# Kernel optimization log

Measured on AMD Instinct MI355X. Metric: run time of the kernel, lower is better.

Reference implementation:

```python
import jax
import jax.numpy as jnp
from jax import lax
import numpy as np

D_MODEL = 1024
BATCH = 4
SEQ = 4096
DEPTH = 2
DEC_BATCH = 16
DEC_SEQ = 64
PAST_LEN = 2048

CHUNK = 64
N_META = 16
RMS_EPS = 1e-6
N_HEADS = 8
HEAD_DIM = 64
ATTN_WIDTH = N_HEADS * HEAD_DIM
ROT_DIM = HEAD_DIM // 4
ROPE_THETA = 500000.0
IDX_HEADS = 4
IDX_DIM = 64
TOPK_MAX = 256
QBLOCK = 128
PAD_CHUNK = 2 ** 30
LRU_WIDTH = 512
LRU_BLOCKS = 8
LRU_BLOCK_DIM = LRU_WIDTH // LRU_BLOCKS
CONV_WIDTH = 4
LRU_C = 8.0
POOL_WIDTH = 512
POOL_WINDOWS = (2, 4, 8, 16)
POOL_GROUPS = 4
POOL_GROUP_DIM = POOL_WIDTH // POOL_GROUPS
POOL_HIST = 15
N_BRANCH = 3
BRANCH_WIDTH = 512
COL_SIZES = (ATTN_WIDTH, ATTN_WIDTH, ATTN_WIDTH, ATTN_WIDTH, IDX_HEADS * IDX_DIM, IDX_DIM, IDX_HEADS,
             LRU_WIDTH, LRU_WIDTH, POOL_WIDTH, POOL_WIDTH, N_BRANCH * D_MODEL)
N_IN = 4 * ATTN_WIDTH + IDX_HEADS * IDX_DIM + IDX_DIM + IDX_HEADS + 2 * LRU_WIDTH + 2 * POOL_WIDTH + N_BRANCH * D_MODEL


def rmsnorm(x, g):
    xf = x.astype(jnp.float32)
    y = xf * lax.rsqrt(jnp.mean(xf * xf, axis=-1, keepdims=True) + RMS_EPS) * g.astype(jnp.float32)
    return y.astype(x.dtype)


def rope(x, pos):
    half = ROT_DIM // 2
    inv = ROPE_THETA ** (-jnp.arange(0, ROT_DIM, 2, dtype=jnp.float32) / ROT_DIM)
    ang = pos.astype(jnp.float32)[:, None] * inv[None, :]
    cos = jnp.cos(ang)[None, :, None, :]
    sin = jnp.sin(ang)[None, :, None, :]
    xf = x.astype(jnp.float32)
    x1 = xf[..., :half]
    x2 = xf[..., half:ROT_DIM]
    out = jnp.concatenate([x1 * cos - x2 * sin, x2 * cos + x1 * sin, xf[..., ROT_DIM:]], axis=-1)
    return out.astype(x.dtype)


def sparse_attention(q, k, v, qi, ki, wi, q_chunk, k_chunk, topk):
    B, T = q.shape[0], q.shape[1]
    blk = min(QBLOCK, T)
    nb = -(-T // blk)
    pad = nb * blk - T

    def to_blocks(a):
        a = jnp.pad(a, [(0, 0), (0, pad)] + [(0, 0)] * (a.ndim - 2))
        return jnp.moveaxis(a.reshape((B, nb, blk) + a.shape[2:]), 1, 0)

    qc = jnp.pad(q_chunk, (0, pad), constant_values=PAD_CHUNK).reshape(nb, blk)
    scale = HEAD_DIM ** -0.5

    def block(args):
        qb, qib, wib, qcb = args
        s_idx = jax.nn.relu(jnp.einsum('bthd,bsd->bths', qib, ki))
        score = jnp.einsum('bth,bths->bts', wib, s_idx).astype(jnp.float32)
        ok = k_chunk[None, :] <= qcb[:, None]
        score = jnp.where(ok[None], score, -jnp.inf)
        top_val, top_idx = lax.top_k(score, topk)
        valid = jnp.isfinite(top_val)
        kg = jax.vmap(lambda kk, ii: kk[ii])(k, top_idx)
        vg = jax.vmap(lambda vv, ii: vv[ii])(v, top_idx)
        logits = jnp.einsum('bthd,btjhd->bthj', qb, kg).astype(jnp.float32) * scale
        logits = jnp.where(valid[:, :, None, :], logits, -jnp.inf)
        p = jax.nn.softmax(logits, axis=-1).astype(v.dtype)
        return jnp.einsum('bthj,btjhd->bthd', p, vg)

    out = lax.map(block, (to_blocks(q), to_blocks(qi), to_blocks(wi), qc))
    out = jnp.moveaxis(out, 0, 1).reshape((B, nb * blk) + out.shape[3:])
    return out[:, :T]


def rglru(xb, conv_st, h0, conv_w, conv_b, wa, ba, wx, bx, lam):
    B, T, W = xb.shape
    xp = jnp.concatenate([conv_st.astype(xb.dtype), xb], axis=1)
    xc = conv_b + xp[:, 0:T] * conv_w[0]
    for j in range(1, CONV_WIDTH):
        xc = xc + xp[:, j:j + T] * conv_w[j]
    xblk = xc.reshape(B, T, LRU_BLOCKS, LRU_BLOCK_DIM)
    r = jax.nn.sigmoid(jnp.einsum('btnc,ncd->btnd', xblk, wa).reshape(B, T, W) + ba)
    i = jax.nn.sigmoid(jnp.einsum('btnc,ncd->btnd', xblk, wx).reshape(B, T, W) + bx)
    log_a = -LRU_C * r.astype(jnp.float32) * jax.nn.softplus(-lam.astype(jnp.float32))
    a = jnp.exp(log_a)
    b = jnp.sqrt(-jnp.expm1(2.0 * log_a)) * (i * xc).astype(jnp.float32)
    b = b.at[:, 0].add(a[:, 0] * h0.astype(jnp.float32))

    def combine(e1, e2):
        a1, b1 = e1
        a2, b2 = e2
        return a1 * a2, a2 * b1 + b2

    _, h = lax.associative_scan(combine, (a, b), axis=1)
    return h.astype(xb.dtype), xp[:, -(CONV_WIDTH - 1):], h[:, -1].astype(xb.dtype)


def pool_mix(xc, pool_st, n_hist, pool_w, pool_scale):
    B, T, W = xc.shape
    xp = jnp.concatenate([pool_st.astype(xc.dtype), xc], axis=1).astype(jnp.float32)
    cs = jnp.concatenate([jnp.zeros((B, 1, W), jnp.float32), jnp.cumsum(xp, axis=1)], axis=1)
    t = jnp.arange(T)
    outs = []
    for g, w in enumerate(POOL_WINDOWS):
        sl = slice(g * POOL_GROUP_DIM, (g + 1) * POOL_GROUP_DIM)
        upper = cs[:, POOL_HIST + 1:POOL_HIST + 1 + T, sl]
        lower = cs[:, POOL_HIST + 1 - w:POOL_HIST + 1 - w + T, sl]
        cnt = jnp.minimum(w, t + 1 + n_hist).astype(jnp.float32)[None, :, None]
        outs.append((upper - lower) / cnt)
    pooled = jnp.concatenate(outs, axis=-1) - xp[:, POOL_HIST:]
    mixed = jnp.einsum('btgc,gcd->btgd', pooled.reshape(B, T, POOL_GROUPS, POOL_GROUP_DIM),
                       pool_w.astype(jnp.float32)).reshape(B, T, W) * pool_scale.astype(jnp.float32)
    return mixed.astype(xc.dtype), xp[:, -POOL_HIST:].astype(xc.dtype)


def mixer_layer(x, pos, q_chunk, k_chunk, topk, n_hist, k_past, v_past, ki_past, conv_st, lru_st, pool_st,
                norm_g, w_in, conv_w, conv_b, lru_wa, lru_ba, lru_wx, lru_bx, lru_lambda, pool_w, pool_scale,
                w_branch_out, w_out):
    B, T, _ = x.shape
    hn = rmsnorm(x, norm_g)
    proj = jnp.einsum('btd,dn->btn', hn, w_in)
    splits = np.cumsum(COL_SIZES)[:-1].tolist()
    q, k, v, ga, qi, ki, wi, xb, gb, xc, gc, gm = jnp.split(proj, splits, axis=-1)
    q = rope(q.reshape(B, T, N_HEADS, HEAD_DIM), pos)
    k = rope(k.reshape(B, T, N_HEADS, HEAD_DIM), pos)
    v = v.reshape(B, T, N_HEADS, HEAD_DIM)
    qi = rope(qi.reshape(B, T, IDX_HEADS, IDX_DIM), pos)
    ki = rope(ki[:, :, None, :], pos)[:, :, 0]
    k_all = jnp.concatenate([k_past.astype(k.dtype), k], axis=1)
    v_all = jnp.concatenate([v_past.astype(v.dtype), v], axis=1)
    ki_all = jnp.concatenate([ki_past.astype(ki.dtype), ki], axis=1)
    attn = sparse_attention(q, k_all, v_all, qi, ki_all, wi, q_chunk, k_chunk, topk).reshape(B, T, ATTN_WIDTH)
    y_a = attn * jax.nn.silu(ga)
    hb, conv_new, lru_new = rglru(xb, conv_st, lru_st, conv_w, conv_b, lru_wa, lru_ba, lru_wx, lru_bx, lru_lambda)
    y_b = hb * jax.nn.silu(gb)
    hc, pool_new = pool_mix(xc, pool_st, n_hist, pool_w, pool_scale)
    y_c = hc * jax.nn.silu(gc)
    branches = jnp.stack([y_a, y_b, y_c], axis=2)
    proj_b = jnp.einsum('btnc,ncd->btnd', branches, w_branch_out)
    gates = jax.nn.sigmoid(gm.reshape(B, T, N_BRANCH, D_MODEL))
    merged = jnp.sum(gates * proj_b, axis=2)
    out = x + jnp.einsum('btd,de->bte', merged, w_out)
    return out, (k, v, ki, conv_new, lru_new, pool_new)


def run_trunk(x, pos, q_chunk, k_chunk, topk, n_hist, k_past, v_past, ki_past, conv_st, lru_st, pool_st,
              norm_g, w_in, conv_w, conv_b, lru_wa, lru_ba, lru_wx, lru_bx, lru_lambda, pool_w, pool_scale,
              w_branch_out, w_out, final_norm_g):
    news = [[], [], [], [], [], []]
    for l in range(DEPTH):
        x, new = mixer_layer(x, pos, q_chunk, k_chunk, topk, n_hist, k_past[l], v_past[l], ki_past[l],
                             conv_st[l], lru_st[l], pool_st[l], norm_g[l], w_in[l], conv_w[l], conv_b[l],
                             lru_wa[l], lru_ba[l], lru_wx[l], lru_bx[l], lru_lambda[l], pool_w[l],
                             pool_scale[l], w_branch_out[l], w_out[l])
        for lst, arr in zip(news, new):
            lst.append(arr)
    y = rmsnorm(x, final_norm_g)
    k_n, v_n, ki_n, conv_n, lru_n, pool_n = [jnp.stack(lst) for lst in news]
    return y, k_n, v_n, ki_n, conv_n, lru_n, pool_n


def setup_inputs(seed: int = 0) -> dict:
    key = jax.random.key(seed)
    ks = jax.random.split(key, 24)
    f32 = jnp.float32
    nrm = lambda k, shape, s: jax.random.normal(k, shape, f32) * s
    u = jax.random.uniform(ks[16], (DEPTH, LRU_WIDTH), f32, minval=0.9, maxval=0.999)
    a0 = u ** (1.0 / LRU_C)
    lru_lambda = jnp.log(a0) - jnp.log1p(-a0)
    return {
        'x_prompt': nrm(ks[0], (BATCH, SEQ, D_MODEL), 1.0),
        'x_sample': nrm(ks[1], (DEC_BATCH, DEC_SEQ, D_MODEL), 1.0),
        'cache_k': nrm(ks[2], (DEPTH, DEC_BATCH, PAST_LEN, N_HEADS, HEAD_DIM), 1.0),
        'cache_v': nrm(ks[3], (DEPTH, DEC_BATCH, PAST_LEN, N_HEADS, HEAD_DIM), 1.0),
        'cache_kidx': nrm(ks[4], (DEPTH, DEC_BATCH, PAST_LEN, IDX_DIM), 1.0),
        'state_conv': nrm(ks[5], (DEPTH, DEC_BATCH, CONV_WIDTH - 1, LRU_WIDTH), 1.0),
        'state_lru': nrm(ks[6], (DEPTH, DEC_BATCH, LRU_WIDTH), 0.5),
        'state_pool': nrm(ks[7], (DEPTH, DEC_BATCH, POOL_HIST, POOL_WIDTH), 1.0),
        'meta_tokens': nrm(ks[8], (N_META, D_MODEL), 1.0),
        'norm_g': 1.0 + nrm(ks[9], (DEPTH, D_MODEL), 0.02),
        'w_in': nrm(ks[10], (DEPTH, D_MODEL, N_IN), D_MODEL ** -0.5),
        'conv_w': nrm(ks[11], (DEPTH, CONV_WIDTH, LRU_WIDTH), CONV_WIDTH ** -0.5),
        'conv_b': nrm(ks[12], (DEPTH, LRU_WIDTH), 0.01),
        'lru_wa': nrm(ks[13], (DEPTH, LRU_BLOCKS, LRU_BLOCK_DIM, LRU_BLOCK_DIM), LRU_BLOCK_DIM ** -0.5),
        'lru_ba': nrm(ks[14], (DEPTH, LRU_WIDTH), 0.01),
        'lru_wx': nrm(ks[15], (DEPTH, LRU_BLOCKS, LRU_BLOCK_DIM, LRU_BLOCK_DIM), LRU_BLOCK_DIM ** -0.5),
        'lru_bx': nrm(ks[17], (DEPTH, LRU_WIDTH), 0.01),
        'lru_lambda': lru_lambda,
        'pool_w': nrm(ks[18], (DEPTH, POOL_GROUPS, POOL_GROUP_DIM, POOL_GROUP_DIM), POOL_GROUP_DIM ** -0.5),
        'pool_scale': 1.0 + nrm(ks[19], (DEPTH, POOL_WIDTH), 0.02),
        'w_branch_out': nrm(ks[20], (DEPTH, N_BRANCH, BRANCH_WIDTH, D_MODEL), BRANCH_WIDTH ** -0.5),
        'w_out': nrm(ks[21], (DEPTH, D_MODEL, D_MODEL), D_MODEL ** -0.5),
        'final_norm_g': 1.0 + nrm(ks[22], (D_MODEL,), 0.02),
    }


def reference(x_prompt, x_sample, cache_k, cache_v, cache_kidx, state_conv, state_lru, state_pool,
              meta_tokens, norm_g, w_in, conv_w, conv_b, lru_wa, lru_ba, lru_wx, lru_bx, lru_lambda,
              pool_w, pool_scale, w_branch_out, w_out, final_norm_g):
    weights = (norm_g, w_in, conv_w, conv_b, lru_wa, lru_ba, lru_wx, lru_bx, lru_lambda, pool_w, pool_scale,
               w_branch_out, w_out, final_norm_g)
# ... rest of the reference not shown
```

## Files before the change

### kernel.hip

```cpp
#include <hip/hip_runtime.h>
#include <hip/hip_cooperative_groups.h>
#include <stdint.h>
#include <cstdio>
namespace cg = cooperative_groups;
#ifndef PROBE
#define PROBE 0
#endif

typedef unsigned short bfr;
typedef __attribute__((ext_vector_type(8))) short bf16x8;
typedef __attribute__((ext_vector_type(4))) float f32x4;
typedef __attribute__((ext_vector_type(2))) float f32x2;
typedef __attribute__((ext_vector_type(2))) __bf16 bf2_t;
#define DI __device__ __forceinline__
#define MFMA16(a, b, c) __builtin_amdgcn_mfma_f32_16x16x32_bf16((a), (b), (c), 0, 0, 0)

constexpr int DM = 1024;
constexpr int NB_P = 4, T_P = 4112, SEQ_P = 4096, NMETA = 16;
constexpr int NB_S = 16, T_S = 64, PAST = 2048, S_S = 2112;
constexpr int ROWS_P = NB_P * T_P;
constexpr int ROWS = ROWS_P + NB_S * T_S;
constexpr int MPAD = 17536;
constexpr int NIN = 7492, NPAD = 7552;
constexpr int KP_PAD = 4128;
// ... 92 lines not shown
  if (mapmode) sn = n < 2368 ? n : (n < 7488 ? n + 4 : (n < 7492 ? 2368 + (n - 7488) : -1));
  float v[16];
#pragma unroll
  for (int i = 0; i < 16; ++i) v[i] = sn >= 0 ? src[(long)(k0 + i * 4 + kk0) * sld + sn] : 0.f;
#pragma unroll
  for (int i = 0; i < 16; ++i) tile[(i * 4 + kk0) * 65 + nn] = v[i];
  __syncthreads();
#pragma unroll
  for (int i = 0; i < 16; ++i) {
    int nn2 = i * 4 + (tid >> 6), kk = tid & 63;
    dst[(long)(n0 + nn2) * dld + k0 + kk] = f2bf(tile[kk * 65 + nn2]);
  }
  __syncthreads();
}

DI void convert_cache(const Params& p, int layer, char*) {
  const int tid = get_tid();
  bfr* kbs = (bfr*)(p.ws + W_KBS);
  bfr* vts = (bfr*)(p.ws + W_VTS);
  bfr* kibs = (bfr*)(p.ws + W_KIBS);
  for (int it = blockIdx.x; it < NB_S * 32 * 8; it += gridDim.x) {
    int sb = it >> 8, r = it & 255, kt = r >> 3, nt = r & 7;
    tc_tile(p.cache_v + ((long)(layer * NB_S + sb) * PAST) * 512, 512, vts + (long)sb * 512 * S_S, S_S, kt * 64, nt * 64,
            (float*)smem, 0);
  }
  {
    const float4* src = (const float4*)(p.cache_k + (long)layer * NB_S * PAST * 512);
    const long n4 = (long)NB_S * PAST * 512 / 4;
    const long stride = (long)gridDim.x * 256;
    for (long i = (long)blockIdx.x * 256 + tid; i < n4; i += 4 * stride) {
      float4 v[4];
#pragma unroll
      for (int u = 0; u < 4; ++u) { const long ii = i + u * stride; v[u] = ii < n4 ? src[ii] : make_float4(0.f, 0.f, 0.f, 0.f); }
#pragma unroll
      for (int u = 0; u < 4; ++u) {
        const long ii = i + u * stride;
        if (ii < n4) {
          const long e = ii * 4;
          const int sb = (int)(e / ((long)PAST * 512));
          const long rem = e - (long)sb * PAST * 512;
          uint2 o; o.x = pack2(v[u].x, v[u].y); o.y = pack2(v[u].z, v[u].w);
          *(uint2*)(kbs + (long)sb * S_S * 512 + rem) = o;
        }
      }
    }
  }
  {
    const float4* src = (const float4*)(p.cache_kidx + (long)layer * NB_S * PAST * 64);
    const long n4 = (long)NB_S * PAST * 64 / 4;
    const long stride = (long)gridDim.x * 256;
    for (long i = (long)blockIdx.x * 256 + tid; i < n4; i += 4 * stride) {
      float4 v[4];
#pragma unroll
      for (int u = 0; u < 4; ++u) { const long ii = i + u * stride; v[u] = ii < n4 ? src[ii] : make_float4(0.f, 0.f, 0.f, 0.f); }
#pragma unroll
      for (int u = 0; u < 4; ++u) {
        const long ii = i + u * stride;
        if (ii < n4) {
          const long e = ii * 4;
          const int sb = (int)(e / ((long)PAST * 64));
          const long rem = e - (long)sb * PAST * 64;
          uint2 o; o.x = pack2(v[u].x, v[u].y); o.y = pack2(v[u].z, v[u].w);
          *(uint2*)(kibs + (long)sb * S_S * 64 + rem) = o;
        }
      }
    }
  }
}

DI void norm_phase(const Params& p, int mode) {
  const int tid = get_tid(), wid = __builtin_amdgcn_readfirstlane(tid >> 6), lane = tid & 63;
  float* xres = (float*)(p.ws + W_XRES);
  bfr* hn = (bfr*)(p.ws + W_HN);
  const float* g = mode == 0 ? p.norm_g : (mode == 1 ? p.norm_g + 1024 : p.final_g);
  for (int row = blockIdx.x * 4 + wid; row < ROWS; row += gridDim.x * 4) {
    int isP, sq, t;
    decode_row(row, isP, sq, t);
    const float* src;
    if (mode == 0) {
      if (isP) src = t < NMETA ? p.meta + (long)t * 1024 : p.x_prompt + ((long)sq * SEQ_P + t - NMETA) * 1024;
      else src = p.x_sample + (long)(row - ROWS_P) * 1024;
    } else src = xres + (long)row * 1024;
    float4 v[4];
    float ss = 0.f;
#pragma unroll
    for (int i = 0; i < 4; ++i) {
      v[i] = ((const float4*)src)[lane + i * 64];
      ss += v[i].x * v[i].x + v[i].y * v[i].y + v[i].z * v[i].z + v[i].w * v[i].w;
    }
#pragma unroll
    for (int o = 32; o >= 1; o >>= 1) ss += __shfl_xor(ss, o);
    const float inv = rsqrtf(ss * (1.f / 1024.f) + 1e-6f);
    float* dsty = nullptr;
    if (mode == 2) {
      if (isP) { if (t >= NMETA) dsty = p.out + O_YP + ((long)sq * SEQ_P + t - NMETA) * 1024; }
      else dsty = p.out + O_YS + (long)(row - ROWS_P) * 1024;
    }
#pragma unroll
    for (int i = 0; i < 4; ++i) {
      float4 gg = ((const float4*)g)[lane + i * 64];
      float4 y;
      y.x = v[i].x * inv * gg.x; y.y = v[i].y * inv * gg.y; y.z = v[i].z * inv * gg.z; y.w = v[i].w * inv * gg.w;
      if (mode == 0) ((float4*)(xres + (long)row * 1024))[lane + i * 64] = v[i];
      if (mode < 2) {
        uint2 o; o.x = pack2(y.x, y.y); o.y = pack2(y.z, y.w);
        *(uint2*)(hn + (long)row * 1024 + (lane + i * 64) * 4) = o;
      } else if (dsty) ((float4*)dsty)[lane + i * 64] = y;
    }
  }
}

DI void prep_phase(const Params& p, char*) {
  const int tid = get_tid();
  for (int it = blockIdx.x; it < 2 * 118 * 16; it += gridDim.x) {
    int l = it / (118 * 16), r = it % (118 * 16), nt = r / 16, kt = r % 16;
    tc_tile(p.w_in + (long)l * 1024 * NIN, NIN, (bfr*)(p.ws + W_WINT) + (long)l * NPAD * 1024, 1024, kt * 64, nt * 64,
            (float*)smem, 1);
  }
  for (int it = blockIdx.x; it < 6 * 16 * 8; it += gridDim.x) {
    int mtx = it / 128, r = it % 128, nt = r / 8, kt = r % 8;
    tc_tile(p.w_branch_out + (long)mtx * 512 * 1024, 1024, (bfr*)(p.ws + W_WBT) + (long)mtx * 1024 * 512, 512, kt * 64,
            nt * 64, (float*)smem, 0);
  }
  for (int it = blockIdx.x; it < 2 * 16 * 16; it += gridDim.x) {
    int l = it / 256, r = it % 256, nt = r / 16, kt = r % 16;
    tc_tile(p.w_out + (long)l * 1024 * 1024, 1024, (bfr*)(p.ws + W_WOT) + (long)l * 1024 * 1024, 1024, kt * 64, nt * 64,
            (float*)smem, 0);
  }
  for (int it = blockIdx.x; it < 32; it += gridDim.x) {
    int which = it >> 4, mtx = it & 15;
    tc_tile((which ? p.lru_wx : p.lru_wa) + (long)mtx * 4096, 64, (bfr*)(p.ws + (which ? W_WXT : W_WAT)) + (long)mtx * 4096,
            64, 0, 0, (float*)smem, 0);
  }
  for (int it = blockIdx.x; it < 32; it += gridDim.x) {
    int mtx = it >> 2, r = it & 3, nt = r >> 1, kt = r & 1;
    tc_tile(p.pool_w + (long)mtx * 16384, 128, (bfr*)(p.ws + W_PWT) + (long)mtx * 16384, 128, kt * 64, nt * 64,
            (float*)smem, 0);
  }
  {
    float2* rt = (float2*)(p.ws + W_ROPE);
    for (int e = blockIdx.x * 256 + tid; e < T_P * 8; e += gridDim.x * 256) {
      int pos = e >> 3, d = e & 7;
      float inv = powf(500000.f, -(float)d * 0.125f);
      float ang = (float)pos * inv;
      rt[e] = make_float2(cosf(ang), sinf(ang));
    }
  }
  convert_cache(p, 0, smem);
  norm_phase(p, 0);
}

template <int NF>
DI void gemm128(const bfr* A, int lda, const bfr* Bt, int ldb, int K, int brow, int bcol, char*, f32x4 (&acc)[4][NF],
             bool chained = false, bool first = true, int nbrow = -1, int nbcol = 0) {
  const int tid = get_tid(), wid = __builtin_amdgcn_readfirstlane(tid >> 6), lane = tid & 63, wr = wid >> 1, wc = wid & 1, fr = lane & 15, fq = lane >> 4;
  const int r0 = tid >> 3;
  const int cg = ((tid & 7) ^ (r0 & 7)) * 8;
  const bfr* ga = A + (long)(brow + r0) * lda + cg;
  const bfr* gb = Bt + (long)(bcol + r0) * ldb + cg;
  const long a32 = (long)32 * lda, b32 = (long)32 * ldb;
  const int nk = K / 64;
  auto stage = [&](int kt, int buf) {
    char* SA = smem + buf * 32768;
    char* SB = SA + 16384;
#pragma unroll
    for (int i = 0; i < 4; ++i)
      __builtin_amdgcn_global_load_lds((const unsigned*)(ga + i * a32 + kt * 64), (unsigned*)(SA + tid * 16 + i * 4096), 16, 0, 0);
#pragma unroll
    for (int i = 0; i < NF; ++i)
      __builtin_amdgcn_global_load_lds((const unsigned*)(gb + i * b32 + kt * 64), (unsigned*)(SB + tid * 16 + i * 4096), 16, 0, 0);
  };
  if (!chained || first) {
    asm volatile("s_waitcnt vmcnt(0)" ::: "memory");
    __syncthreads();
    stage(0, 0);
  }
  const unsigned lds0 = (unsigned)(size_t)smem;
  const unsigned sw0 = (unsigned)((fq ^ (fr & 7)) * 16), sw1 = (unsigned)(((4 + fq) ^ (fr & 7)) * 16);
  const unsigned arow = lds0 + (wr * 64 + fr) * 128, brw = lds0 + 16384 + (wc * NF * 16 + fr) * 128;
  for (int kt = 0; kt < nk; ++kt) {
    asm volatile("s_waitcnt vmcnt(0)" ::: "memory");
    __builtin_amdgcn_s_barrier();
    if (kt + 1 < nk) stage(kt + 1, (kt + 1) & 1);
    else if (chained && nbrow >= 0) {
      const bfr* na = A + (long)(nbrow + r0) * lda + cg;
      const bfr* nb = Bt + (long)(nbcol + r0) * ldb + cg;
#pragma unroll
      for (int i = 0; i < 4; ++i)
        __builtin_amdgcn_global_load_lds((const unsigned*)(na + i * a32), (unsigned*)(smem + tid * 16 + i * 4096), 16, 0, 0);
#pragma unroll
      for (int i = 0; i < NF; ++i)
        __builtin_amdgcn_global_load_lds((const unsigned*)(nb + i * b32), (unsigned*)(smem + 16384 + tid * 16 + i * 4096), 16, 0, 0);
    }
    const unsigned bo = (kt & 1) * 32768;
    bf16x8 af[2][4], bfg[2][4];
    if (NF == 4) {
      asm volatile(
          "ds_read_b128 %0, %16\n\tds_read_b128 %1, %16 offset:2048\n\tds_read_b128 %2, %16 offset:4096\n\tds_read_b128 %3, %16 offset:6144\n\t"
          "ds_read_b128 %4, %17\n\tds_read_b128 %5, %17 offset:2048\n\tds_read_b128 %6, %17 offset:4096\n\tds_read_b128 %7, %17 offset:6144\n\t"
          "ds_read_b128 %8, %18\n\tds_read_b128 %9, %18 offset:2048\n\tds_read_b128 %10, %18 offset:4096\n\tds_read_b128 %11, %18 offset:6144\n\t"
          "ds_read_b128 %12, %19\n\tds_read_b128 %13, %19 offset:2048\n\tds_read_b128 %14, %19 offset:4096\n\tds_read_b128 %15, %19 offset:6144\n\t"
          "s_waitcnt lgkmcnt(0)"
          : "=&v"(af[0][0]), "=&v"(af[0][1]), "=&v"(af[0][2]), "=&v"(af[0][3]), "=&v"(bfg[0][0]), "=&v"(bfg[0][1]), "=&v"(bfg[0][2]), "=&v"(bfg[0][3]),
            "=&v"(af[1][0]), "=&v"(af[1][1]), "=&v"(af[1][2]), "=&v"(af[1][3]), "=&v"(bfg[1][0]), "=&v"(bfg[1][1]), "=&v"(bfg[1][2]), "=&v"(bfg[1][3])
          : "v"(arow + sw0 + bo), "v"(brw + sw0 + bo), "v"(arow + sw1 + bo), "v"(brw + sw1 + bo)
          : "memory");
    } else {
      asm volatile(
          "ds_read_b128 %0, %12\n\tds_read_b128 %1, %12 offset:2048\n\tds_read_b128 %2, %12 offset:4096\n\tds_read_b128 %3, %12 offset:6144\n\t"
          "ds_read_b128 %4, %13\n\tds_read_b128 %5, %13 offset:2048\n\t"
          "ds_read_b128 %6, %14\n\tds_read_b128 %7, %14 offset:2048\n\tds_read_b128 %8, %14 offset:4096\n\tds_read_b128 %9, %14 offset:6144\n\t"
          "ds_read_b128 %10, %15\n\tds_read_b128 %11, %15 offset:2048\n\t"
          "s_waitcnt lgkmcnt(0)"
          : "=&v"(af[0][0]), "=&v"(af[0][1]), "=&v"(af[0][2]), "=&v"(af[0][3]), "=&v"(bfg[0][0]), "=&v"(bfg[0][1]),
            "=&v"(af[1][0]), "=&v"(af[1][1]), "=&v"(af[1][2]), "=&v"(af[1][3]), "=&v"(bfg[1][0]), "=&v"(bfg[1][1])
          : "v"(arow + sw0 + bo), "v"(brw + sw0 + bo), "v"(arow + sw1 + bo), "v"(brw + sw1 + bo)
          : "memory");
    }
#pragma unroll
    for (int ks = 0; ks < 2; ++ks)
#pragma unroll
      for (int m = 0; m < 4; ++m)
#pragma unroll
        for (int n = 0; n < NF; ++n) acc[m][n] = MFMA16(af[ks][m], bfg[ks][n], acc[m][n]);
  }
}

constexpr int EPI_PITCH = 64;
template <int REG>
DI void epi_region(const Params& p, int layer, f32x4 (&acc)[4][4], int rbase0, int rel, int lane, int wid) {
  const int fr = lane & 15, fq = lane >> 4;
  const float2* rt = (const float2*)(p.ws + W_ROPE);
  constexpr bool doRope = (REG == 0 || REG == 1 || REG == 4 || REG == 5);
  constexpr bool staged = (REG != 2 && REG != 11);
  bfr* img = (bfr*)(smem + 32768 + wid * (64 * EPI_PITCH * 2));
#pragma unroll
  for (int m = 0; m < 4; ++m) {
    const int rbase = rbase0 + m * 16 + fq * 4;
    const bool rowsValid = rbase < ROWS;
    int isP, sq, t0;
    decode_row(rowsValid ? rbase : 0, isP, sq, t0);
    if (doRope) {
      const int pos0 = isP ? t0 : PAST + t0;
#pragma unroll
      for (int j = 0; j < 4; ++j) {
        float v = acc[m][0][j];
        float pv = __shfl_xor(v, 8);
        float2 cs = rt[(pos0 + j) * 8 + (fr & 7)];
        acc[m][0][j] = (fr < 8) ? (v * cs.x - pv * cs.y) : (v * cs.x + pv * cs.y);
      }
    }
#pragma unroll
    for (int n = 0; n < 4; ++n) {
      const int col = rel + n * 16 + fr;
      if (REG == 2 && rowsValid) {
        uint2 pk; pk.x = pack2(acc[m][n][0], acc[m][n][1]); pk.y = pack2(acc[m][n][2], acc[m][n][3]);
        if (isP) *(uint2*)((bfr*)(p.ws + W_VTP) + ((long)sq * 512 + col) * KP_PAD + t0) = pk;
        else *(uint2*)((bfr*)(p.ws + W_VTS) + ((long)sq * 512 + col) * S_S + PAST + t0) = pk;
      }
#pragma unroll
      for (int j = 0; j < 4; ++j) {
        const float v = acc[m][n][j];
        const int row = rbase + j, t = t0 + j;
        if (rowsValid) {
          if (REG == 1) { if (isP) p.out[O_KP + ((long)(layer * NB_P + sq) * T_P + t) * 512 + col] = v; else p.out[O_KS + ((long)(layer * NB_S + sq) * T_S + t) * 512 + col] = v; }
          if (REG == 2) { if (isP) p.out[O_VP + ((long)(layer * NB_P + sq) * T_P + t) * 512 + col] = v; else p.out[O_VS + ((long)(layer * NB_S + sq) * T_S + t) * 512 + col] = v; }
          if (REG == 5) { if (isP) p.out[O_KIP + ((long)(layer * NB_P + sq) * T_P + t) * 64 + col] = v; else p.out[O_KIS + ((long)(layer * NB_S + sq) * T_S + t) * 64 + col] = v; }
          if (REG == 6) {
            if (isP) { if (t >= T_P - 3) p.out[O_CONVP + ((long)(layer * NB_P + sq) * 3 + (t - (T_P - 3))) * 512 + col] = v; }
            else { if (t >= T_S - 3) p.out[O_CONVS + ((long)(layer * NB_S + sq) * 3 + (t - (T_S - 3))) * 512 + col] = v; }
          }
          if (REG == 8) {
            if (isP) { if (t >= T_P - 15) p.out[O_POOLP + ((long)(layer * NB_P + sq) * 15 + (t - (T_P - 15))) * 512 + col] = v; }
            else { if (t >= T_S - 15) p.out[O_POOLS + ((long)(layer * NB_S + sq) * 15 + (t - (T_S - 15))) * 512 + col] = v; }
          }
          if (REG == 11) { if (col < 4) ((float*)(p.ws + W_WIB))[(long)row * 4 + col] = v; }
        }
        if (staged) {
          float y = v;
          if (REG == 3 || REG == 7 || REG == 9) y = silu(v);
          if (REG == 10) y = sigm(v);
          img[(m * 16 + fq * 4 + j) * EPI_PITCH + n * 16 + fr] = f2bf(y);
        }
      }
    }
  }
  if (staged) {
    asm volatile("s_waitcnt lgkmcnt(0)" ::: "memory");
#pragma unroll
    for (int it = 0; it < 8; ++it) {
      const int r = it * 8 + (lane >> 3), ch = lane & 7;
      const int row = rbase0 + r;
      if (row < ROWS) {
        int isP, sq, t;
        decode_row(row, isP, sq, t);
        bfr* dst;
        if (REG == 0) dst = (bfr*)(p.ws + W_QB) + (long)row * 512;
        else if (REG == 1) dst = isP ? (bfr*)(p.ws + W_KBP) + ((long)sq * KP_PAD + t) * 512 : (bfr*)(p.ws + W_KBS) + ((long)sq * S_S + PAST + t) * 512;
        else if (REG == 3) dst = (bfr*)(p.ws + W_GA) + (long)row * 512;
        else if (REG == 4) dst = (bfr*)(p.ws + W_QIB) + (long)row * 256;
        else if (REG == 5) dst = isP ? (bfr*)(p.ws + W_KIBP) + ((long)sq * KP_PAD + t) * 64 : (bfr*)(p.ws + W_KIBS) + ((long)sq * S_S + PAST + t) * 64;
        else if (REG == 6) dst = (bfr*)(p.ws + W_XBB) + (long)row * 512;
        else if (REG == 7) dst = (bfr*)(p.ws + W_GB) + (long)row * 512;
        else if (REG == 8) dst = (bfr*)(p.ws + W_XCB) + (long)row * 512;
        else if (REG == 9) dst = (bfr*)(p.ws + W_GC) + (long)row * 512;
        else dst = (bfr*)(p.ws + W_GM) + (long)row * 3072;
        const uint4 val = *(const uint4*)(img + r * EPI_PITCH + ch * 8);
        *(uint4*)(dst + rel + ch * 8) = val;
      }
    }
  }
}

DI void epi_inproj(const Params& p, int layer, f32x4 (&acc)[4][4], int brow, int bcol) {
  const int tid = get_tid(), wid = __builtin_amdgcn_readfirstlane(tid >> 6), lane = tid & 63, wr = wid >> 1, wc = wid & 1;
  const int c0 = bcol + wc * 64;
  const int rb = brow + wr * 64;
  asm volatile("s_waitcnt lgkmcnt(0)" ::: "memory");
  __builtin_amdgcn_s_barrier();
  if (c0 < C_K) epi_region<0>(p, layer, acc, rb, c0 - C_Q, lane, wid);
  else if (c0 < C_V) epi_region<1>(p, layer, acc, rb, c0 - C_K, lane, wid);
  else if (c0 < C_GA) epi_region<2>(p, layer, acc, rb, c0 - C_V, lane, wid);
  else if (c0 < C_QI) epi_region<3>(p, layer, acc, rb, c0 - C_GA, lane, wid);
  else if (c0 < C_KI) epi_region<4>(p, layer, acc, rb, c0 - C_QI, lane, wid);
  else if (c0 < C_XB) epi_region<5>(p, layer, acc, rb, c0 - C_KI, lane, wid);
  else if (c0 < C_GB) epi_region<6>(p, layer, acc, rb, c0 - C_XB, lane, wid);
  else if (c0 < C_XC) epi_region<7>(p, layer, acc, rb, c0 - C_GB, lane, wid);
  else if (c0 < C_GC) epi_region<8>(p, layer, acc, rb, c0 - C_XC, lane, wid);
  else if (c0 < C_GM) epi_region<9>(p, layer, acc, rb, c0 - C_GC, lane, wid);
  else if (c0 < C_WI) epi_region<10>(p, layer, acc, rb, c0 - C_GM, lane, wid);
  else epi_region<11>(p, layer, acc, rb, c0 - C_WI, lane, wid);
}

DI void phase_inproj(const Params& p, int layer, char*) {
  const bfr* A = (const bfr*)(p.ws + W_HN);
  const bfr* Bt = (const bfr*)(p.ws + W_WINT) + (long)layer * NPAD * 1024;
  constexpr int NTM = MPAD / 128, NTN = NPAD / 128;
  const int rank = sh_xinfo[0], nloc = sh_xinfo[1], ia = sh_xinfo[2], na = sh_xinfo[3];
  const int nbase = NTN / na, nrem = NTN % na;
  const int nn = nbase + (ia < nrem ? 1 : 0), n0 = ia * nbase + min(ia, nrem);
  const int target = (NTM * NTN + na - 1) / na;
  const int keep = min(NTM * nn, target);
  int poff = 0, stot = 0;
  for (int a = 0; a < na; ++a) {
    const int o = NTM * (nbase + (a < nrem ? 1 : 0)), kp = min(o, target);
    if (a < ia) poff += target - kp;
    stot += o - kp;
  }
  const int dend = min(poff + (target - keep), stot);
  const int kown = rank < keep ? (keep - rank + nloc - 1) / nloc : 0;
  auto get_tile = [&](int k, int& tm_, int& tn_) -> bool {
    if (k < kown) { const int i = rank + k * nloc; tm_ = i / nn; tn_ = n0 + (i - tm_ * nn); return true; }
    const int e = poff + rank + (k - kown) * nloc;
    if (e >= dend) return false;
    int accs = 0;
    for (int a = 0; a < na; ++a) {
      const int nna = nbase + (a < nrem ? 1 : 0), o = NTM * nna, kp = min(o, target), sp = o - kp;
      if (e < accs + sp) {
        const int i = kp + (e - accs);
        tm_ = i / nna;
        tn_ = a * nbase + min(a, nrem) + (i - tm_ * nna);
        return true;
      }
      accs += sp;
    }
    return false;
  };
  bool first = true;
  int tm = 0, tn = 0;
  bool have = get_tile(0, tm, tn);
#pragma unroll 1
  for (int k = 0; have; ++k) {
    int tm2 = 0, tn2 = 0;
    const bool nxt = get_tile(k + 1, tm2, tn2);
    const int nbr = nxt ? tm2 * 128 : -1, nbc = tn2 * 128;
    f32x4 acc[4][4];
#pragma unroll
    for (int m = 0; m < 4; ++m)
#pragma unroll
      for (int n = 0; n < 4; ++n) acc[m][n] = f32x4{0.f, 0.f, 0.f, 0.f};
    gemm128<4>(A, 1024, Bt, 1024, 1024, tm * 128, tn * 128, smem, acc, true, first, nbr, nbc);
    first = false;
    epi_inproj(p, layer, acc, tm * 128, tn * 128);
    tm = tm2; tn = tn2; have = nxt;
  }
}

DI void phase_merge(const Params& p, int layer, char*) {
  const int tid = get_tid(), wid = __builtin_amdgcn_readfirstlane(tid >> 6), lane = tid & 63, wr = wid >> 1, wc = wid & 1, fr = lane & 15, fq = lane >> 4;
  const bfr* gmb = (const bfr*)(p.ws + W_GM);
  bfr* merged = (bfr*)(p.ws + W_HN);
  constexpr int NTM = MPAD / 128, NTN = 8;
  for (int tile = blockIdx.x; tile < NTM * NTN; tile += gridDim.x) {
    int tn = tile / NTM, tm = tile % NTM;
    const int brow = tm * 128, bcol = tn * 128;
    unsigned tot[4][4][2];
#pragma unroll
    for (int m = 0; m < 4; ++m)
#pragma unroll
      for (int n = 0; n < 4; ++n) { tot[m][n][0] = 0u; tot[m][n][1] = 0u; }
#pragma unroll 1
    for (int br = 0; br < 3; ++br) {
      const bfr* A = (const bfr*)(p.ws + (br == 0 ? W_GA : (br == 1 ? W_GB : W_GC)));
      const bfr* Bt = (const bfr*)(p.ws + W_WBT) + (long)(layer * 3 + br) * 1024 * 512;
      f32x4 acc[4][4];
#pragma unroll
      for (int m = 0; m < 4; ++m)
#pragma unroll
        for (int n = 0; n < 4; ++n) acc[m][n] = f32x4{0.f, 0.f, 0.f, 0.f};
      gemm128<4>(A, 512, Bt, 512, 512, brow, bcol, smem, acc);
#pragma unroll
      for (int m = 0; m < 4; ++m) {
        const int row0 = brow + wr * 64 + m * 16 + fq * 4;
        if (row0 < ROWS) {
#pragma unroll
          for (int n = 0; n < 4; ++n) {
            const int col = bcol + wc * 64 + n * 16 + fr;
            const bfr* gp = gmb + (long)row0 * 3072 + br * 1024 + col;
            const float g0 = bf2f(gp[0]), g1 = bf2f(gp[3072]), g2 = bf2f(gp[2 * 3072]), g3 = bf2f(gp[3 * 3072]);
            const unsigned t0 = tot[m][n][0], t1 = tot[m][n][1];
            tot[m][n][0] = pack2(__uint_as_float(t0 << 16) + g0 * acc[m][n][0], __uint_as_float(t0 & 0xFFFF0000u) + g1 * acc[m][n][1]);
            tot[m][n][1] = pack2(__uint_as_float(t1 << 16) + g2 * acc[m][n][2], __uint_as_float(t1 & 0xFFFF0000u) + g3 * acc[m][n][3]);
          }
        }
      }
    }
#pragma unroll
    for (int m = 0; m < 4; ++m) {
      const int row0 = brow + wr * 64 + m * 16 + fq * 4;
      if (row0 < ROWS) {
#pragma unroll
        for (int n = 0; n < 4; ++n) {
          bfr* mp = merged + (long)row0 * 1024 + bcol + wc * 64 + n * 16 + fr;
          mp[0] = (bfr)(tot[m][n][0] & 0xFFFFu); mp[1024] = (bfr)(tot[m][n][0] >> 16);
          mp[2048] = (bfr)(tot[m][n][1] & 0xFFFFu); mp[3072] = (bfr)(tot[m][n][1] >> 16);
        }
      }
    }
  }
}

DI void phase_out(const Params& p, int layer, char*) {
  const int tid = get_tid(), wid = __builtin_amdgcn_readfirstlane(tid >> 6), lane = tid & 63, wr = wid >> 1, wc = wid & 1, fr = lane & 15, fq = lane >> 4;
  const bfr* A = (const bfr*)(p.ws + W_HN);
  const bfr* Bt = (const bfr*)(p.ws + W_WOT) + (long)layer * 1024 * 1024;
  float* xres = (float*)(p.ws + W_XRES);
  constexpr int NTM = MPAD / 128, NTN = 8;
  for (int tile = blockIdx.x; tile < NTM * NTN; tile += gridDim.x) {
    int tn = tile / NTM, tm = tile % NTM;
    const int brow = tm * 128, bcol = tn * 128;
    f32x4 acc[4][4];
#pragma unroll
    for (int m = 0; m < 4; ++m)
#pragma unroll
      for (int n = 0; n < 4; ++n) acc[m][n] = f32x4{0.f, 0.f, 0.f, 0.f};
    gemm128<4>(A, 1024, Bt, 1024, 1024, brow, bcol, smem, acc);
#pragma unroll
    for (int m = 0; m < 4; ++m)
#pragma unroll
      for (int j = 0; j < 4; ++j) {
        int row = brow + wr * 64 + m * 16 + fq * 4 + j;
        if (row < ROWS) {
#pragma unroll
          for (int n = 0; n < 4; ++n) xres[(long)row * 1024 + bcol + wc * 64 + n * 16 + fr] += acc[m][n][j];
        }
      }
  }
}

constexpr int SEL_QS = 2120;
DI void select_item(const Params& p, int isP, int sq, int c, int sub, char*) {
  const int tid = get_tid(), wid = __builtin_amdgcn_readfirstlane(tid >> 6), lane = tid & 63, fr = lane & 15, fq = lane >> 4;
  int T0, nadm, rowbase;
  const bfr* kib;
  if (isP) {
    if (c == 0) { T0 = 0; nadm = 16; } else { T0 = 16 + 64 * (c - 1) + 16 * sub; nadm = 16 + 64 * c; }
    rowbase = sq * T_P;
    kib = (const bfr*)(p.ws + W_KIBP) + (long)sq * KP_PAD * 64;
  } else {
    T0 = 16 * sub; nadm = S_S; rowbase = ROWS_P + sq * 64;
    kib = (const bfr*)(p.ws + W_KIBS) + (long)sq * S_S * 64;
  }
  unsigned* maskg = (unsigned*)(p.ws + W_MASK);
  const int nsteps = (nadm + 31) >> 5;
  if (nadm <= 256) {
    for (int e = tid; e < 16 * nsteps; e += 256) {
      int q = e / nsteps, s = e - q * nsteps;
      unsigned w = (s * 32 + 32 <= nadm) ? 0xFFFFFFFFu : 0xFFFFu;
      maskg[(long)(rowbase + T0 + q) * MW + s] = w;
    }
    return;
  }
  const int nkt = nadm >> 4;
  const int nmine = (nkt - wid + 3) >> 2;
  const int nregs = (nadm + 63) >> 6;
  const bfr* qib = (const bfr*)(p.ws + W_QIB);
  const float* wib = (const float*)(p.ws + W_WIB);
  unsigned* S = (unsigned*)smem;
#pragma unroll 1
  for (int g = 0; g < 4; ++g) {
    const int qrow = rowbase + T0 + g * 4;
    int koff = (wid * 16 + fr) * 64 + fq * 8;
    asm volatile("" : "+v"(koff));
    const bfr* kbase = kib + koff;
    int nm = nmine;
    asm volatile("" : "+v"(nm));
    nm = __builtin_amdgcn_readfirstlane(nm);
    const bfr* qp = qib + (long)(qrow + (fr >> 2)) * 256 + (fr & 3) * 64 + fq * 8;
    const bf16x8 a0 = *(const bf16x8*)qp;
    const bf16x8 a1 = *(const bf16x8*)(qp + 32);
    const float4 w = *(const float4*)(wib + (long)(qrow + fq) * 4);
    unsigned sc[65];
#pragma unroll
    for (int ch = 0; ch < 5; ++ch) {
      if (ch * 13 < nm) {
        bf16x8 b0[13], b1[13];
#pragma unroll
        for (int u = 0; u < 13; ++u) {
          const int ic = min(ch * 13 + u, nm - 1);
          const bfr* kp = kbase + (long)ic * 4096;
          b0[u] = *(const bf16x8*)kp;
          b1[u] = *(const bf16x8*)(kp + 32);
        }
#pragma unroll
        for (int u = 0; u < 13; ++u) {
          const int i = ch * 13 + u;
          f32x4 a = {0.f, 0.f, 0.f, 0.f};
          a = MFMA16(a0, b0[u], a);
          a = MFMA16(a1, b1[u], a);
          float s = w.x * fmaxf(a[0], 0.f) + w.y * fmaxf(a[1], 0.f) + w.z * fmaxf(a[2], 0.f) + w.w * fmaxf(a[3], 0.f);
          sc[i] = (i < nm) ? sortable(s) : 0u;
        }
      } else {
#pragma unroll
        for (int u = 0; u < 13; ++u) sc[ch * 13 + u] = 0u;
      }
      __builtin_amdgcn_sched_barrier(0);
    }
    unsigned v[65];
    __syncthreads();
#pragma unroll
    for (int i = 0; i < 33; ++i) S[fq * SEL_QS + (i * 4 + wid) * 16 + fr] = sc[i];
    __syncthreads();
#pragma unroll
    for (int j = 0; j < 33; ++j) v[j] = S[wid * SEL_QS + j * 64 + lane];
    if (nregs > 33) {
      __syncthreads();
#pragma unroll
      for (int i = 33; i < 65; ++i) S[fq * SEL_QS + (i * 4 + wid - 132) * 16 + fr] = sc[i];
      __syncthreads();
#pragma unroll
      for (int j = 0; j < 32; ++j) v[33 + j] = S[wid * SEL_QS + j * 64 + lane];
    } else {
#pragma unroll
      for (int j = 0; j < 32; ++j) v[33 + j] = 0u;
    }
    int nr = nregs;
    asm volatile("" : "+v"(nr));
    nr = __builtin_amdgcn_readfirstlane(nr);
    unsigned vmax = 0u;
#pragma unroll
    for (int r = 0; r < 65; ++r) vmax = max(vmax, v[r]);
#pragma unroll
    for (int o = 32; o >= 1; o >>= 1) vmax = max(vmax, (unsigned)__shfl_xor((int)vmax, o));
    vmax = __builtin_amdgcn_readfirstlane(vmax);
    unsigned thr = 0u;
    int exact = 0;
#pragma unroll 1
    for (int bit = 31; bit >= 0; --bit) {
      const unsigned cand = thr | (1u << bit);
      if (cand > vmax) continue;
      int cnt = 0;
#pragma unroll
      for (int ch = 0; ch < 5; ++ch) {
        if (ch * 13 < nr) {
#pragma unroll
          for (int u = 0; u < 13; ++u) cnt += __popcll(__ballot(v[ch * 13 + u] >= cand));
        }
      }
      if (cnt >= 256) {
        thr = cand;
        if (cnt == 256) { exact = 1; break; }
      }
    }
    if (exact) {
      unsigned mn = 0xFFFFFFFFu;
#pragma unroll
      for (int r = 0; r < 65; ++r) mn = min(mn, v[r] >= thr ? v[r] : 0xFFFFFFFFu);
#pragma unroll
      for (int o = 32; o >= 1; o >>= 1) mn = min(mn, (unsigned)__shfl_xor((int)mn, o));
      thr = __builtin_amdgcn_readfirstlane(mn);
    }
    int gt = 0, eq = 0;
#pragma unroll
    for (int r = 0; r < 65; ++r) {
      gt += __popcll(__ballot(v[r] > thr));
      eq += __popcll(__ballot(v[r] == thr));
    }
    const int need = 256 - gt;
    int idxcut = 0x7fffffff;
    if (eq != need) {
      int run = 0;
      bool done = false;
#pragma unroll
      for (int r = 0; r < 65; ++r) {
        if (!done) {
          unsigned long long m = __ballot(v[r] == thr);
          int pc = __popcll(m);
          if (run + pc >= need) {
            const int k = need - run;
            for (int t = 1; t < k; ++t) m &= m - 1ull;
            idxcut = r * 64 + (__ffsll((long long)m) - 1);
            done = true;
          } else run += pc;
        }
      }
    }
    unsigned* mrowp = maskg + (long)(qrow + wid) * MW;
#pragma unroll
// ... 742 lines not shown
```

Baseline: 3.031 ms.

## Chain merge/out GEMM tile prefetch and split tail tiles across blocks

The merge and output-projection phases now use chained gemm128 calls, so the first K-slice of the next tile (or the next branch's A/B operands, via new nA/nBt pointers) is prefetched into LDS while the current tile finishes. When the last wave of tiles would leave most blocks idle, the remaining 128x128 tiles are split into two 128x64 halves handled by twice as many blocks. This targets exposed load latency between tiles and tail imbalance. It adds complexity, and the prefetch into buffer 0 must stay consistent with the double-buffer parity.

```diff
diff --git a/kernel.hip b/kernel.hip
--- a/kernel.hip
+++ b/kernel.hip
@@ -268,7 +268,7 @@
 
 template <int NF>
 DI void gemm128(const bfr* A, int lda, const bfr* Bt, int ldb, int K, int brow, int bcol, char*, f32x4 (&acc)[4][NF],
-             bool chained = false, bool first = true, int nbrow = -1, int nbcol = 0) {
+             bool chained = false, bool first = true, int nbrow = -1, int nbcol = 0, const bfr* nA = nullptr, const bfr* nBt = nullptr) {
   const int tid = get_tid(), wid = __builtin_amdgcn_readfirstlane(tid >> 6), lane = tid & 63, wr = wid >> 1, wc = wid & 1, fr = lane & 15, fq = lane >> 4;
   const int r0 = tid >> 3;
   const int cg = ((tid & 7) ^ (r0 & 7)) * 8;
@@ -299,8 +299,8 @@
     __builtin_amdgcn_s_barrier();
     if (kt + 1 < nk) stage(kt + 1, (kt + 1) & 1);
     else if (chained && nbrow >= 0) {
-      const bfr* na = A + (long)(nbrow + r0) * lda + cg;
-      const bfr* nb = Bt + (long)(nbcol + r0) * ldb + cg;
+      const bfr* na = (nA ? nA : A) + (long)(nbrow + r0) * lda + cg;
+      const bfr* nb = (nBt ? nBt : Bt) + (long)(nbcol + r0) * ldb + cg;
 #pragma unroll
       for (int i = 0; i < 4; ++i)
         __builtin_amdgcn_global_load_lds((const unsigned*)(na + i * a32), (unsigned*)(smem + tid * 16 + i * 4096), 16, 0, 0);
@@ -502,85 +502,123 @@
   }
 }
 
-DI void phase_merge(const Params& p, int layer, char*) {
+template <int NF>
+DI void merge_tile(const Params& p, int layer, int brow, int bcol, bool& first, bool hasNext, int nbrow, int nbcol) {
   const int tid = get_tid(), wid = __builtin_amdgcn_readfirstlane(tid >> 6), lane = tid & 63, wr = wid >> 1, wc = wid & 1, fr = lane & 15, fq = lane >> 4;
   const bfr* gmb = (const bfr*)(p.ws + W_GM);
   bfr* merged = (bfr*)(p.ws + W_HN);
-  constexpr int NTM = MPAD / 128, NTN = 8;
-  for (int tile = blockIdx.x; tile < NTM * NTN; tile += gridDim.x) {
-    int tn = tile / NTM, tm = tile % NTM;
-    const int brow = tm * 128, bcol = tn * 128;
-    unsigned tot[4][4][2];
+  unsigned tot[4][NF][2];
+#pragma unroll
+  for (int m = 0; m < 4; ++m)
+#pragma unroll
+    for (int n = 0; n < NF; ++n) { tot[m][n][0] = 0u; tot[m][n][1] = 0u; }
+#pragma unroll 1
+  for (int br = 0; br < 3; ++br) {
+    const bfr* A = (const bfr*)(p.ws + (br == 0 ? W_GA : (br == 1 ? W_GB : W_GC)));
+    const bfr* Bt = (const bfr*)(p.ws + W_WBT) + (long)(layer * 3 + br) * 1024 * 512;
+    const bfr* nA = (const bfr*)(p.ws + (br == 0 ? W_GB : (br == 1 ? W_GC : W_GA)));
+    const bfr* nBt = (const bfr*)(p.ws + W_WBT) + (long)(layer * 3 + (br == 2 ? 0 : br + 1)) * 1024 * 512;
+    const bool nx = br < 2 || hasNext;
+    f32x4 acc[4][NF];
 #pragma unroll
     for (int m = 0; m < 4; ++m)
 #pragma unroll
-      for (int n = 0; n < 4; ++n) { tot[m][n][0] = 0u; tot[m][n][1] = 0u; }
-#pragma unroll 1
-    for (int br = 0; br < 3; ++br) {
-      const bfr* A = (const bfr*)(p.ws + (br == 0 ? W_GA : (br == 1 ? W_GB : W_GC)));
-      const bfr* Bt = (const bfr*)(p.ws + W_WBT) + (long)(layer * 3 + br) * 1024 * 512;
-      f32x4 acc[4][4];
-#pragma unroll
-      for (int m = 0; m < 4; ++m)
-#pragma unroll
-        for (int n = 0; n < 4; ++n) acc[m][n] = f32x4{0.f, 0.f, 0.f, 0.f};
-      gemm128<4>(A, 512, Bt, 512, 512, brow, bcol, smem, acc);
-#pragma unroll
-      for (int m = 0; m < 4; ++m) {
-        const int row0 = brow + wr * 64 + m * 16 + fq * 4;
-        if (row0 < ROWS) {
-#pragma unroll
-          for (int n = 0; n < 4; ++n) {
-            const int col = bcol + wc * 64 + n * 16 + fr;
-            const bfr* gp = gmb + (long)row0 * 3072 + br * 1024 + col;
-            const float g0 = bf2f(gp[0]), g1 = bf2f(gp[3072]), g2 = bf2f(gp[2 * 3072]), g3 = bf2f(gp[3 * 3072]);
-            const unsigned t0 = tot[m][n][0], t1 = tot[m][n][1];
-            tot[m][n][0] = pack2(__uint_as_float(t0 << 16) + g0 * acc[m][n][0], __uint_as_float(t0 & 0xFFFF0000u) + g1 * acc[m][n][1]);
-            tot[m][n][1] = pack2(__uint_as_float(t1 << 16) + g2 * acc[m][n][2], __uint_as_float(t1 & 0xFFFF0000u) + g3 * acc[m][n][3]);
-          }
-        }
-      }
-    }
+      for (int n = 0; n < NF; ++n) acc[m][n] = f32x4{0.f, 0.f, 0.f, 0.f};
+    gemm128<NF>(A, 512, Bt, 512, 512, brow, bcol, smem, acc, true, first, nx ? (br < 2 ? brow : nbrow) : -1, br < 2 ? bcol : nbcol, nA, nBt);
+    first = false;
 #pragma unroll
     for (int m = 0; m < 4; ++m) {
       const int row0 = brow + wr * 64 + m * 16 + fq * 4;
       if (row0 < ROWS) {
 #pragma unroll
-        for (int n = 0; n < 4; ++n) {
-          bfr* mp = merged + (long)row0 * 1024 + bcol + wc * 64 + n * 16 + fr;
-          mp[0] = (bfr)(tot[m][n][0] & 0xFFFFu); mp[1024] = (bfr)(tot[m][n][0] >> 16);
-          mp[2048] = (bfr)(tot[m][n][1] & 0xFFFFu); mp[3072] = (bfr)(tot[m][n][1] >> 16);
+        for (int n = 0; n < NF; ++n) {
+          const int col = bcol + wc * (NF * 16) + n * 16 + fr;
+          const bfr* gp = gmb + (long)row0 * 3072 + br * 1024 + col;
+          const float g0 = bf2f(gp[0]), g1 = bf2f(gp[3072]), g2 = bf2f(gp[2 * 3072]), g3 = bf2f(gp[3 * 3072]);
+          const unsigned t0 = tot[m][n][0], t1 = tot[m][n][1];
+          tot[m][n][0] = pack2(__uint_as_float(t0 << 16) + g0 * acc[m][n][0], __uint_as_float(t0 & 0xFFFF0000u) + g1 * acc[m][n][1]);
+          tot[m][n][1] = pack2(__uint_as_float(t1 << 16) + g2 * acc[m][n][2], __uint_as_float(t1 & 0xFFFF0000u) + g3 * acc[m][n][3]);
         }
       }
     }
   }
-}
-
-DI void phase_out(const Params& p, int layer, char*) {
+#pragma unroll
+  for (int m = 0; m < 4; ++m) {
+    const int row0 = brow + wr * 64 + m * 16 + fq * 4;
+    if (row0 < ROWS) {
+#pragma unroll
+      for (int n = 0; n < NF; ++n) {
+        bfr* mp = merged + (long)row0 * 1024 + bcol + wc * (NF * 16) + n * 16 + fr;
+        mp[0] = (bfr)(tot[m][n][0] & 0xFFFFu); mp[1024] = (bfr)(tot[m][n][0] >> 16);
+        mp[2048] = (bfr)(tot[m][n][1] & 0xFFFFu); mp[3072] = (bfr)(tot[m][n][1] >> 16);
+      }
+    }
+  }
+}
+
+DI void phase_merge(const Params& p, int layer, char*) {
+  constexpr int NTM = MPAD / 128, NTN = 8, NT = NTM * NTN;
+  const int G = gridDim.x;
+  const int nfull = (NT / G) * G, rem = NT - nfull;
+  const bool split = rem > 0 && 2 * rem <= G;
+  const int lim = split ? nfull : NT;
+  bool first = true;
+  for (int tile = blockIdx.x; tile < lim; tile += G) {
+    const int tn = tile / NTM, tm = tile % NTM;
+    const int t2 = tile + G;
+    const bool hasNext = t2 < lim;
+    merge_tile<4>(p, layer, tm * 128, tn * 128, first, hasNext, (t2 % NTM) * 128, (t2 / NTM) * 128);
+  }
+  if (split && (int)blockIdx.x < 2 * rem) {
+    const int tile = nfull + ((int)blockIdx.x >> 1), half = blockIdx.x & 1;
+    const int tn = tile / NTM, tm = tile % NTM;
+    bool f2 = true;
+    merge_tile<2>(p, layer, tm * 128, tn * 128 + half * 64, f2, false, 0, 0);
+  }
+}
+
+template <int NF>
+DI void out_tile(const Params& p, int layer, int brow, int bcol, bool& first, bool hasNext, int nbrow, int nbcol) {
   const int tid = get_tid(), wid = __builtin_amdgcn_readfirstlane(tid >> 6), lane = tid & 63, wr = wid >> 1, wc = wid & 1, fr = lane & 15, fq = lane >> 4;
   const bfr* A = (const bfr*)(p.ws + W_HN);
   const bfr* Bt = (const bfr*)(p.ws + W_WOT) + (long)layer * 1024 * 1024;
   float* xres = (float*)(p.ws + W_XRES);
-  constexpr int NTM = MPAD / 128, NTN = 8;
-  for (int tile = blockIdx.x; tile < NTM * NTN; tile += gridDim.x) {
-    int tn = tile / NTM, tm = tile % NTM;
-    const int brow = tm * 128, bcol = tn * 128;
-    f32x4 acc[4][4];
-#pragma unroll
-    for (int m = 0; m < 4; ++m)
-#pragma unroll
-      for (int n = 0; n < 4; ++n) acc[m][n] = f32x4{0.f, 0.f, 0.f, 0.f};
-    gemm128<4>(A, 1024, Bt, 1024, 1024, brow, bcol, smem, acc);
-#pragma unroll
-    for (int m = 0; m < 4; ++m)
-#pragma unroll
-      for (int j = 0; j < 4; ++j) {
-        int row = brow + wr * 64 + m * 16 + fq * 4 + j;
-        if (row < ROWS) {
-#pragma unroll
-          for (int n = 0; n < 4; ++n) xres[(long)row * 1024 + bcol + wc * 64 + n * 16 + fr] += acc[m][n][j];
-        }
-      }
+  f32x4 acc[4][NF];
+#pragma unroll
+  for (int m = 0; m < 4; ++m)
+#pragma unroll
+    for (int n = 0; n < NF; ++n) acc[m][n] = f32x4{0.f, 0.f, 0.f, 0.f};
+  gemm128<NF>(A, 1024, Bt, 1024, 1024, brow, bcol, smem, acc, true, first, hasNext ? nbrow : -1, nbcol);
+  first = false;
+#pragma unroll
+  for (int m = 0; m < 4; ++m)
+#pragma unroll
+    for (int j = 0; j < 4; ++j) {
+      int row = brow + wr * 64 + m * 16 + fq * 4 + j;
+      if (row < ROWS) {
+#pragma unroll
+        for (int n = 0; n < NF; ++n) xres[(long)row * 1024 + bcol + wc * (NF * 16) + n * 16 + fr] += acc[m][n][j];
+      }
+    }
+}
+
+DI void phase_out(const Params& p, int layer, char*) {
+  constexpr int NTM = MPAD / 128, NTN = 8, NT = NTM * NTN;
+  const int G = gridDim.x;
+  const int nfull = (NT / G) * G, rem = NT - nfull;
+  const bool split = rem > 0 && 2 * rem <= G;
+  const int lim = split ? nfull : NT;
+  bool first = true;
+  for (int tile = blockIdx.x; tile < lim; tile += G) {
+    const int tn = tile / NTM, tm = tile % NTM;
+    const int t2 = tile + G;
+    out_tile<4>(p, layer, tm * 128, tn * 128, first, t2 < lim, (t2 % NTM) * 128, (t2 / NTM) * 128);
+  }
+  if (split && (int)blockIdx.x < 2 * rem) {
+    const int tile = nfull + ((int)blockIdx.x >> 1), half = blockIdx.x & 1;
+    const int tn = tile / NTM, tm = tile % NTM;
+    bool f2 = true;
+    out_tile<2>(p, layer, tm * 128, tn * 128 + half * 64, f2, false, 0, 0);
   }
 }
 
```

New measurement: 3.002 ms. No clear change (-0.9%).
